# Kernel tuning notes

Hardware: AMD Instinct MI355X
Metric: run time of the kernel (lower is better)

Reference implementation:

```python
import jax, jax.numpy as jnp
from jax import lax

D_MODEL = 1024
BATCH = 16
SEQ = 4096
DEPTH = 1
DEC_BATCH = 32
DEC_SEQ = 64
PAST_LEN = 4096

CHUNK = 64
Q_BLOCK = 128
HEAD_DIM = 64
N_HEADS_A = 8
N_KV_A = 2
N_IDX_HEADS = 8
IDX_DIM = 64
TOPK_MAX = 256
N_HEADS_B = 8
MIX_WIDTH = (N_HEADS_A + N_HEADS_B) * HEAD_DIM
ROT_DIM = HEAD_DIM // 4
ROPE_THETA = 500000.0
D_FF = 2816
LN_EPS = 1e-5
ALPHA = (2.0 * DEPTH) ** 0.25
BETA = (8.0 * DEPTH) ** -0.25
COL_SIZES = (N_HEADS_A * HEAD_DIM, N_KV_A * HEAD_DIM, N_KV_A * HEAD_DIM,
             N_IDX_HEADS * IDX_DIM, IDX_DIM, N_IDX_HEADS,
             N_HEADS_B * HEAD_DIM, N_HEADS_B * HEAD_DIM, N_HEADS_B * HEAD_DIM, N_HEADS_B)
N_IN = sum(COL_SIZES)


def layer_norm(x, g, b):
    xf = x.astype(jnp.float32)
    mu = jnp.mean(xf, axis=-1, keepdims=True)
    var = jnp.mean(jnp.square(xf - mu), axis=-1, keepdims=True)
    return ((xf - mu) * lax.rsqrt(var + LN_EPS) * g.astype(jnp.float32) + b.astype(jnp.float32)).astype(x.dtype)


def swiglu(x, w_gate, w_up, w_down):
    return (jax.nn.silu(x @ w_gate) * (x @ w_up)) @ w_down


def macaron_half(x, g, b, w_gate, w_up, w_down):
    return layer_norm(ALPHA * x + 0.5 * swiglu(x, w_gate, w_up, w_down), g, b)


def partial_rope(x, pos):
    half = ROT_DIM // 2
    inv_freq = ROPE_THETA ** (-jnp.arange(half, dtype=jnp.float32) * 2.0 / ROT_DIM)
    ang = pos.astype(jnp.float32)[:, None] * inv_freq[None, :]
    cos = jnp.cos(ang)[None, :, None, :].astype(x.dtype)
    sin = jnp.sin(ang)[None, :, None, :].astype(x.dtype)
    x1 = x[..., :half]
    x2 = x[..., half:ROT_DIM]
    return jnp.concatenate([x1 * cos - x2 * sin, x2 * cos + x1 * sin, x[..., ROT_DIM:]], axis=-1)


def project(h, pos, w_in, b_f):
    B, T = h.shape[0], h.shape[1]
    z = h @ w_in
    parts = []
    off = 0
    for s in COL_SIZES:
        parts.append(z[..., off:off + s])
        off += s
    q_a, k_a, v_a, q_i, k_i, w_i, q_b, k_b, v_b, f_b = parts
    q_a = partial_rope(q_a.reshape(B, T, N_HEADS_A, HEAD_DIM), pos)
    k_a = partial_rope(k_a.reshape(B, T, N_KV_A, HEAD_DIM), pos)
    v_a = v_a.reshape(B, T, N_KV_A, HEAD_DIM)
    q_i = partial_rope(q_i.reshape(B, T, N_IDX_HEADS, IDX_DIM), pos)
    k_i = partial_rope(k_i.reshape(B, T, 1, IDX_DIM), pos)[:, :, 0]
    w_i = w_i * (N_IDX_HEADS ** -0.5)
    q_b = q_b.reshape(B, T, N_HEADS_B, HEAD_DIM)
    k_b = k_b.reshape(B, T, N_HEADS_B, HEAD_DIM)
    v_b = v_b.reshape(B, T, N_HEADS_B, HEAD_DIM)
    logf_b = jax.nn.log_sigmoid((f_b + b_f).astype(jnp.float32))
    return q_a, k_a, v_a, q_i, k_i, w_i, q_b, k_b, v_b, logf_b


def dsa_block(q, qi, wi, qpos, k, v, ki, k_sel):
    B, Tq = q.shape[0], q.shape[1]
    S = k.shape[1]
    rel = jax.nn.relu(jnp.einsum('bthi,bsi->bths', qi, ki) * (IDX_DIM ** -0.5))
    score = jnp.einsum('bth,bths->bts', wi, rel).astype(jnp.float32)
    qchunk = qpos // CHUNK
    admissible = (jnp.arange(S, dtype=jnp.int32) // CHUNK)[None, :] <= qchunk[:, None]
    score = jnp.where(admissible[None], score, -jnp.inf)
    _, idx = lax.top_k(score, k_sel)
    valid = (idx // CHUNK) <= qchunk[None, :, None]
    kg = jax.vmap(lambda kk, ii: kk[ii])(k, idx)
    vg = jax.vmap(lambda vv, ii: vv[ii])(v, idx)
    qg = q.reshape(B, Tq, N_KV_A, N_HEADS_A // N_KV_A, HEAD_DIM)
    logits = jnp.einsum('bthgd,btnhd->bthgn', qg, kg).astype(jnp.float32) * (HEAD_DIM ** -0.5)
    logits = jnp.where(valid[:, :, None, None, :], logits, -jnp.inf)
    p = jax.nn.softmax(logits, axis=-1).astype(v.dtype)
    o = jnp.einsum('bthgn,btnhd->bthgd', p, vg)
    return o.reshape(B, Tq, N_HEADS_A * HEAD_DIM)


def fox_block(q, cq, qpos, k, v, ck_t):
    B, Tq = q.shape[0], q.shape[1]
    S = k.shape[1]
    logits = jnp.einsum('bthd,bshd->bhts', q, k).astype(jnp.float32) * (HEAD_DIM ** -0.5)
    bias = jnp.transpose(cq, (0, 2, 1))[..., :, None] - ck_t[..., None, :]
    causal = jnp.arange(S, dtype=jnp.int32)[None, :] <= qpos[:, None]
    logits = jnp.where(causal, logits + bias, -jnp.inf)
    p = jax.nn.softmax(logits, axis=-1).astype(v.dtype)
    o = jnp.einsum('bhts,bshd->bthd', p, v)
    return o.reshape(B, Tq, N_HEADS_B * HEAD_DIM)


def mixer_prompt(q_a, k_a, v_a, q_i, k_i, w_i, q_b, k_b, v_b, logf_b):
    B, T = q_a.shape[0], q_a.shape[1]
    nb = T // Q_BLOCK
    k_sel = min(TOPK_MAX, T // 4)
    pos = jnp.arange(T, dtype=jnp.int32)
    cum = jnp.cumsum(logf_b, axis=1)
    ck_t = jnp.transpose(cum, (0, 2, 1))

    def blocks(a):
        return jnp.moveaxis(a.reshape((B, nb, Q_BLOCK) + a.shape[2:]), 1, 0)

    def body(xs):
        qa, qi, wi, qb, cq, qpos = xs
        oa = dsa_block(qa, qi, wi, qpos, k_a, v_a, k_i, k_sel)
        ob = fox_block(qb, cq, qpos, k_b, v_b, ck_t)
        return jnp.concatenate([oa, ob], axis=-1)

    out = lax.map(body, (blocks(q_a), blocks(q_i), blocks(w_i), blocks(q_b), blocks(cum),
                         pos.reshape(nb, Q_BLOCK)))
    return jnp.moveaxis(out, 0, 1).reshape(B, T, MIX_WIDTH)


def mixer_sample(q_a, k_a, v_a, q_i, k_i, w_i, q_b, k_b, v_b, logf_b, pos,
                 c_k_a, c_v_a, c_kidx, c_k_b, c_v_b, c_logf):
    past = c_k_a.shape[1]
    ka_all = jnp.concatenate([c_k_a, k_a], axis=1)
    va_all = jnp.concatenate([c_v_a, v_a], axis=1)
    ki_all = jnp.concatenate([c_kidx, k_i], axis=1)
    kb_all = jnp.concatenate([c_k_b, k_b], axis=1)
    vb_all = jnp.concatenate([c_v_b, v_b], axis=1)
    L = ka_all.shape[1]
    k_sel = min(TOPK_MAX, L // 4)
    cum = jnp.cumsum(jnp.concatenate([c_logf.astype(jnp.float32), logf_b], axis=1), axis=1)
    oa = dsa_block(q_a, q_i, w_i, pos, ka_all, va_all, ki_all, k_sel)
    ob = fox_block(q_b, cum[:, past:], pos, kb_all, vb_all, jnp.transpose(cum, (0, 2, 1)))
    return jnp.concatenate([oa, ob], axis=-1)


def setup_inputs(seed: int = 0) -> dict:
    key = jax.random.key(seed)
    ks = jax.random.split(key, 24)
    f32 = jnp.float32
    nrm = lambda k, shape, scale: jax.random.normal(k, shape, f32) * scale
    cache_rows = (DEPTH, DEC_BATCH, PAST_LEN)
    return {
        "x_prompt": nrm(ks[0], (BATCH, SEQ, D_MODEL), 1.0),
        "x_sample": nrm(ks[1], (DEC_BATCH, DEC_SEQ, D_MODEL), 1.0),
        "cache_k_a": nrm(ks[2], cache_rows + (N_KV_A, HEAD_DIM), 1.0),
        "cache_v_a": nrm(ks[3], cache_rows + (N_KV_A, HEAD_DIM), 1.0),
        "cache_kidx_a": nrm(ks[4], cache_rows + (IDX_DIM,), 1.0),
        "cache_k_b": nrm(ks[5], cache_rows + (N_HEADS_B, HEAD_DIM), 1.0),
        "cache_v_b": nrm(ks[6], cache_rows + (N_HEADS_B, HEAD_DIM), 1.0),
        "cache_logf_b": jax.nn.log_sigmoid(jax.random.uniform(ks[7], cache_rows + (N_HEADS_B,), f32, 1.0, 5.0)
                                           + nrm(ks[8], cache_rows + (N_HEADS_B,), 1.0)),
        "w_in": nrm(ks[9], (DEPTH, D_MODEL, N_IN), D_MODEL ** -0.5),
        "b_f": jax.random.uniform(ks[10], (DEPTH, N_HEADS_B), f32, 1.0, 5.0),
        "w_out": nrm(ks[11], (DEPTH, MIX_WIDTH, D_MODEL), BETA * MIX_WIDTH ** -0.5),
        "ln1_g": 1.0 + nrm(ks[12], (DEPTH, D_MODEL), 0.05),
        "ln1_b": nrm(ks[13], (DEPTH, D_MODEL), 0.02),
        "ffn1_w_gate": nrm(ks[14], (DEPTH, D_MODEL, D_FF), D_MODEL ** -0.5),
        "ffn1_w_up": nrm(ks[15], (DEPTH, D_MODEL, D_FF), D_MODEL ** -0.5),
        "ffn1_w_down": nrm(ks[16], (DEPTH, D_FF, D_MODEL), BETA * D_FF ** -0.5),
        "ln2_g": 1.0 + nrm(ks[17], (DEPTH, D_MODEL), 0.05),
        "ln2_b": nrm(ks[18], (DEPTH, D_MODEL), 0.02),
        "ln3_g": 1.0 + nrm(ks[19], (DEPTH, D_MODEL), 0.05),
        "ln3_b": nrm(ks[20], (DEPTH, D_MODEL), 0.02),
        "ffn2_w_gate": nrm(ks[21], (DEPTH, D_MODEL, D_FF), D_MODEL ** -0.5),
        "ffn2_w_up": nrm(ks[22], (DEPTH, D_MODEL, D_FF), D_MODEL ** -0.5),
        "ffn2_w_down": nrm(ks[23], (DEPTH, D_FF, D_MODEL), BETA * D_FF ** -0.5),
    }


def reference(x_prompt, x_sample, cache_k_a, cache_v_a, cache_kidx_a, cache_k_b, cache_v_b, cache_logf_b,
              w_in, b_f, w_out, ln1_g, ln1_b, ffn1_w_gate, ffn1_w_up, ffn1_w_down,
              ln2_g, ln2_b, ln3_g, ln3_b, ffn2_w_gate, ffn2_w_up, ffn2_w_down):
    seq = x_prompt.shape[1]
    dec_seq = x_sample.shape[1]
    past = cache_k_a.shape[2]
    pos_p = jnp.arange(seq, dtype=jnp.int32)
    pos_s = past + jnp.arange(dec_seq, dtype=jnp.int32)
    xp = x_prompt
    xs = x_sample
    rows_p = []
    rows_s = []
    for l in range(DEPTH):
        hp = macaron_half(xp, ln1_g[l], ln1_b[l], ffn1_w_gate[l], ffn1_w_up[l], ffn1_w_down[l])
        qa, ka, va, qi, ki, wi, qb, kb, vb, lfb = project(hp, pos_p, w_in[l], b_f[l])
        mp = mixer_prompt(qa, ka, va, qi, ki, wi, qb, kb, vb, lfb)
        hp = layer_norm(ALPHA * hp + mp @ w_out[l], ln2_g[l], ln2_b[l])
        xp = macaron_half(hp, ln3_g[l], ln3_b[l], ffn2_w_gate[l], ffn2_w_up[l], ffn2_w_down[l])
        rows_p.append((ka, va, ki, kb, vb, lfb))
        hs = macaron_half(xs, ln1_g[l], ln1_b[l], ffn1_w_gate[l], ffn1_w_up[l], ffn1_w_down[l])
        qa, ka, va, qi, ki, wi, qb, kb, vb, lfb = project(hs, pos_s, w_in[l], b_f[l])
        ms = mixer_sample(qa, ka, va, qi, ki, wi, qb, kb, vb, lfb, pos_s,
                          cache_k_a[l], cache_v_a[l], cache_kidx_a[l], cache_k_b[l], cache_v_b[l], cache_logf_b[l])
        hs = layer_norm(ALPHA * hs + ms @ w_out[l], ln2_g[l], ln2_b[l])
        xs = macaron_half(hs, ln3_g[l], ln3_b[l], ffn2_w_gate[l], ffn2_w_up[l], ffn2_w_down[l])
        rows_s.append((ka, va, ki, kb, vb, lfb))
    new_k_a_p, new_v_a_p, new_kidx_p, new_k_b_p, new_v_b_p, new_logf_p = [jnp.stack(a, axis=0) for a in zip(*rows_p)]
    new_k_a_s, new_v_a_s, new_kidx_s, new_k_b_s, new_v_b_s, new_logf_s = [jnp.stack(a, axis=0) for a in zip(*rows_s)]
    y_prompt = xp
    y_sample = xs
    return (y_prompt, y_sample,
            new_k_a_p, new_v_a_p, new_kidx_p, new_k_b_p, new_v_b_p, new_logf_p,
            new_k_a_s, new_v_a_s, new_kidx_s, new_k_b_s, new_v_b_s, new_logf_s)
```

## Files before the change

kernel.hip:

```cpp
#include <hip/hip_runtime.h>
#include <hip/hip_cooperative_groups.h>
#include <cstdio>
#include <cstdint>
namespace cg = cooperative_groups;

constexpr int NP = 65536, NS = 2048, NTOK = NP + NS, DMODEL = 1024, DFF = 2816, NPROJ = 3072;
constexpr float ALPHA_RES = 1.189207115002721f;
constexpr float LNEPS = 1e-5f;
constexpr size_t O_YP = 0, O_YS = 67108864, O_KAP = 69206016, O_VAP = 77594624, O_KIP = 85983232, O_KBP = 90177536, O_VBP = 123731968,
                 O_LFP = 157286400, O_KAS = 157810688, O_VAS = 158072832, O_KIS = 158334976, O_KBS = 158466048, O_VBS = 159514624, O_LFS = 160563200;

namespace pg8 {
#define PG8_LAS __attribute__((address_space(3)))
typedef unsigned short bf16_t;
typedef short bf16x8 __attribute__((ext_vector_type(8)));
typedef float f32x4 __attribute__((ext_vector_type(4)));
typedef unsigned u32x4 __attribute__((ext_vector_type(4)));
constexpr int BM = 256, BK = 64, HALF = 128, HTB = HALF * BK * 2  , STAGE_BYTES = 8 * HTB, NXCD = 8, WGM = 8;

__host__ __device__ __forceinline__ int lds_byte(int r, int c) { const int st = (r >> 4) * 2 + (c >> 5), rr = r & 15, cc = c & 31, ob = rr * 64 + cc * 2; return st * 1024 + (ob ^ (((ob >> 9) & 1) << 5)); }
__host__ __device__ __forceinline__ void stage_rc(int b, int& R, int& C) { const int st = b / 1024, sb = b % 1024, swz = sb ^ (((sb >> 9) & 1) << 5); R = (st >> 1) * 16 + swz / 64; C = (st & 1) * 32 + (swz % 64) / 2; }
__host__ __device__ __forceinline__ int perm32(int rho) { const int n = rho >> 4, i = rho & 15; return 8 * (i >> 2) + 4 * n + (i & 3); }

struct Unit { int pm, pn; };
// ... 218 lines not shown
                for (int m = 0; m < 4; ++m)
#pragma unroll
                    for (int n = 0; n < 2; ++n) acc[a][b][m][n] = (f32x4){0.f, 0.f, 0.f, 0.f};
        cur = nxt; cA = nA; cB = nB; ++ui;
        if constexpr (ALIGN_EPI) { if (wr == 1) PG8_BAR; }
    }
    PG8_WAIT_V(0);
    if constexpr (!ALIGN_EPI) { if (wr == 0) PG8_BAR; }
    PG8_BAR;
    if constexpr (Epi::AFTER_DRAIN) { E.fused(acc, cur, wr, wc, fr, fq, lds, wid, lane); S.done(cur); }
#undef PG8_SA
#undef PG8_SB
#undef PG8_STAGE
#undef PG8_LDA
#undef PG8_LDB
#undef PG8_MMA
#undef PG8_WAIT_V
#undef PG8_WAIT_L
#undef PG8_BAR
#undef PG8_SCHED
}
}

#define LAS __attribute__((address_space(3)))
typedef unsigned short bf16_t;
typedef short bf16x8 __attribute__((ext_vector_type(8)));
typedef short s16x4 __attribute__((ext_vector_type(4)));
typedef float f32x4 __attribute__((ext_vector_type(4)));
typedef float f32x16 __attribute__((ext_vector_type(16)));
typedef unsigned u32x4 __attribute__((ext_vector_type(4)));
typedef unsigned u32x2 __attribute__((ext_vector_type(2)));
typedef LAS const char* lds_cptr;
typedef LAS char* lds_ptr;
using pg8::cvt_pk_bf16;

constexpr size_t MiB = 1u << 20;
constexpr size_t WS_CTL = 0, WS_ROPE = 1 * MiB, WS_W1C = 2 * MiB, WS_W1D = 14 * MiB, WS_W2C = 20 * MiB, WS_W2D = 32 * MiB, WS_WIN = 38 * MiB, WS_WOUT = 44 * MiB,
                 WS_WI = 46 * MiB, WS_CUMP = 51 * MiB, WS_CUMS = 53 * MiB, WS_BMS = 58 * MiB, WS_BMP = 60 * MiB, WS_XB = 92 * MiB, WS_H1B = 224 * MiB, WS_MIX = 356 * MiB,
                 WS_ACT = 488 * MiB, WS_KIC = 860 * MiB, WS_END = 876 * MiB;
constexpr int BMS_W = 66;
constexpr int LDS_BYTES = 147456;

#define BAR_LDS() asm volatile("s_waitcnt lgkmcnt(0)\n\ts_barrier" ::: "memory")
namespace att {
constexpr float C2 = 0.125f * 1.4426950408889634f, LOG2E = 1.4426950408889634f;
constexpr int L_KV = 0, L_CKT = 32768, L_WSF = 33280, L_Q = 35328, L_OST = 36864, L_QST = 69632;
__device__ __forceinline__ int crow(int r, int hi) { return (r & 3) + 8 * (r >> 2) + 4 * hi; }
__device__ __forceinline__ s16x4 vtr(lds_cptr p) { typedef short v4i16_t __attribute__((ext_vector_type(4))); return __builtin_bit_cast(s16x4, __builtin_amdgcn_ds_read_tr16_b64_v4i16((LAS v4i16_t*)p)); }
__device__ __forceinline__ float xhalf_max(float m) { auto rr = __builtin_amdgcn_permlane32_swap(__float_as_uint(m), __float_as_uint(m), false, false); return fmaxf(__uint_as_float(rr[0]), __uint_as_float(rr[1])); }
__device__ __forceinline__ float xhalf_sum(float m) { auto rr = __builtin_amdgcn_permlane32_swap(__float_as_uint(m), __float_as_uint(m), false, false); return __uint_as_float(rr[0]) + __uint_as_float(rr[1]); }
__device__ __forceinline__ void qkt(f32x16& p0, f32x16& p1, lds_cptr Kslot, lds_cptr qst, int lane, int r32, int hi) {
    lds_cptr kb = Kslot + hi * 1024 + r32 * 16;
    bf16x8 b0[4], b1[4], q[4];
#pragma unroll
    for (int d0 = 0; d0 < 4; ++d0) { b0[d0] = *(const LAS bf16x8*)(kb + d0 * 2048); b1[d0] = *(const LAS bf16x8*)(kb + d0 * 2048 + 512); q[d0] = *(const LAS bf16x8*)(qst + d0 * 1024 + lane * 16); }
    __builtin_amdgcn_sched_barrier(0);
#pragma unroll
    for (int d0 = 0; d0 < 4; ++d0) { p0 = __builtin_amdgcn_mfma_f32_32x32x16_bf16(b0[d0], q[d0], p0, 0, 0, 0); p1 = __builtin_amdgcn_mfma_f32_32x32x16_bf16(b1[d0], q[d0], p1, 0, 0, 0); }
}
__device__ __forceinline__ void pv(f32x16* o, lds_cptr vp, const u32x4* pw) {
    s16x4 lo[2][4], hi[2][4];
#pragma unroll
    for (int ks = 0; ks < 4; ++ks)
#pragma unroll
        for (int d0 = 0; d0 < 2; ++d0) { lo[d0][ks] = vtr(vp + d0 * 4096 + ks * 1024); hi[d0][ks] = vtr(vp + d0 * 4096 + ks * 1024 + 512); }
    __builtin_amdgcn_sched_barrier(0);
#pragma unroll
    for (int ks = 0; ks < 4; ++ks)
#pragma unroll
        for (int d0 = 0; d0 < 2; ++d0) {
            const bf16x8 b = (bf16x8){lo[d0][ks][0], lo[d0][ks][1], lo[d0][ks][2], lo[d0][ks][3], hi[d0][ks][0], hi[d0][ks][1], hi[d0][ks][2], hi[d0][ks][3]};
            o[d0] = __builtin_amdgcn_mfma_f32_32x32x16_bf16(__builtin_bit_cast(bf16x8, pw[ks]), b, o[d0], 0, 0, 0);
        }
}
struct WaveState { float m, l; f32x16 o[2]; };
__device__ __forceinline__ void ws_init(WaveState& s) { s.m = -INFINITY; s.l = 0.f; s.o[0] = f32x16{}; s.o[1] = f32x16{}; }
__device__ __forceinline__ void softmax_pv(WaveState& s, f32x16& p0, f32x16& p1, lds_cptr Vslot, LAS float* wsf, int lane, int r32, int hi) {
    float ra = fmaxf(p0[0], p1[0]), rb = fmaxf(p0[1], p1[1]);
#pragma unroll
    for (int r = 2; r < 16; r += 2) { ra = fmaxf(fmaxf(ra, p0[r]), p1[r]); rb = fmaxf(fmaxf(rb, p0[r + 1]), p1[r + 1]); }
    const float rm = xhalf_max(fmaxf(ra, rb));
    const float mn = fmaxf(s.m, rm), ms = (mn == -INFINITY) ? 0.f : mn;
    const float alpha = __builtin_amdgcn_exp2f(s.m - ms);
    float sa = 0.f, sb = 0.f;
#pragma unroll
    for (int r = 0; r < 16; ++r) { p0[r] = __builtin_amdgcn_exp2f(p0[r] - ms); p1[r] = __builtin_amdgcn_exp2f(p1[r] - ms); sa += p0[r]; sb += p1[r]; }
    s.l = s.l * alpha + (sa + sb); s.m = mn;
    if (__any(alpha != 1.0f)) {
        if (hi == 0) wsf[r32] = alpha;
#pragma unroll
        for (int j = 0; j < 4; ++j) { const f32x4 a = *(const LAS f32x4*)(wsf + 8 * j + 4 * hi);
#pragma unroll
            for (int i = 0; i < 4; ++i) { s.o[0][4 * j + i] *= a[i]; s.o[1][4 * j + i] *= a[i]; } }
    }
    u32x4 pw[4];
#pragma unroll
    for (int k = 0; k < 2; ++k) {
        pw[k]     = (u32x4){cvt_pk_bf16(p0[8 * k], p0[8 * k + 1]), cvt_pk_bf16(p0[8 * k + 2], p0[8 * k + 3]), cvt_pk_bf16(p0[8 * k + 4], p0[8 * k + 5]), cvt_pk_bf16(p0[8 * k + 6], p0[8 * k + 7])};
        pw[2 + k] = (u32x4){cvt_pk_bf16(p1[8 * k], p1[8 * k + 1]), cvt_pk_bf16(p1[8 * k + 2], p1[8 * k + 3]), cvt_pk_bf16(p1[8 * k + 4], p1[8 * k + 5]), cvt_pk_bf16(p1[8 * k + 6], p1[8 * k + 7])};
    }
    lds_cptr vp = Vslot + ((lane >> 4) & 1) * 32 + (lane & 3) * 8 + (4 * hi + ((lane & 15) >> 2)) * 64;
    pv(s.o, vp, pw);
}
__device__ __forceinline__ u32x4 pack8(f32x4 a, f32x4 b) { return (u32x4){cvt_pk_bf16(a[0], a[1]), cvt_pk_bf16(a[2], a[3]), cvt_pk_bf16(b[0], b[1]), cvt_pk_bf16(b[2], b[3])}; }
__device__ __forceinline__ void wave_store(WaveState& s, bf16_t* outp, LAS float* wsf, LAS bf16_t* stg, int lane, int r32, int hi) {
    const float lt = xhalf_sum(s.l);
    if (hi == 0) wsf[r32] = __builtin_amdgcn_rcpf(lt);
#pragma unroll
    for (int j = 0; j < 4; ++j) { const f32x4 a = *(const LAS f32x4*)(wsf + 8 * j + 4 * hi);
#pragma unroll
        for (int i = 0; i < 4; ++i) { const int r = 4 * j + i, orow = crow(r, hi);
            stg[orow * 64 + r32] = (bf16_t)(cvt_pk_bf16(s.o[0][r] * a[i], 0.f) & 0xffffu); stg[orow * 64 + 32 + r32] = (bf16_t)(cvt_pk_bf16(s.o[1][r] * a[i], 0.f) & 0xffffu); } }
#pragma unroll
    for (int i = 0; i < 4; ++i) { const int row = i * 8 + (lane >> 3), ch = lane & 7; const u32x4 v = *(const LAS u32x4*)(stg + row * 64 + ch * 8); *(u32x4*)(outp + (size_t)row * DMODEL + ch * 8) = v; }
}

struct SharedUnit {
    int NT, ncache; const float* Kc; const float* Vc; int pc; const bf16_t* Kn; const bf16_t* Vn; int pn;
    const bf16_t* qrow;
    bf16_t* outp;
    const float* ck; int qpos_w;
    const unsigned long long* bm;
    int ncw;
    int t0, dt;
};
template <int MODE> __device__ __forceinline__ void run_shared(const SharedUnit& U, lds_ptr lds) {
    const int tid = threadIdx.x, lane = tid & 63, r32 = lane & 31, hi = lane >> 5, wid = __builtin_amdgcn_readfirstlane(tid >> 6);
    LAS float* wsf = (LAS float*)(lds + L_WSF) + wid * 64; LAS bf16_t* stg = (LAS bf16_t*)(lds + L_OST) + wid * 2048;
    lds_ptr qst = lds + L_QST + wid * 4096;
#pragma unroll
    for (int d0 = 0; d0 < 4; ++d0) { const u32x4 w = *(const u32x4*)(U.qrow + d0 * 16 + hi * 8); u32x4 o;
#pragma unroll
        for (int i = 0; i < 4; ++i) o[i] = cvt_pk_bf16(__uint_as_float(w[i] << 16) * C2, __uint_as_float(w[i] & 0xffff0000u) * C2);
        *(LAS u32x4*)(qst + d0 * 1024 + lane * 16) = o; }
    WaveState st; ws_init(st);
    const int vkey = 16 * (wid & 3) + (lane >> 2), vd = (wid >> 2) * 32 + (lane & 3) * 8;
    f32x4 ak0, ak1, av0, av1, bk0, bk1, bv0, bv1; float ack = 0.f, bck = 0.f; unsigned long long abm = 0ull, bbm = 0ull, bmw0 = 0ull, bmw1 = 0ull;
#define SH_LOAD(S, i) do { const int t_ = tl; tl += U.dt; \
        if (t_ < U.ncache) { const float* kp = U.Kc + (size_t)(t_ * 64 + lane) * U.pc + wid * 8; const float* vp = U.Vc + (size_t)(t_ * 64 + vkey) * U.pc + vd; \
            S##k0 = *(const f32x4*)kp; S##k1 = *(const f32x4*)(kp + 4); S##v0 = *(const f32x4*)vp; S##v1 = *(const f32x4*)(vp + 4); } \
        else { const int tt = t_ - U.ncache; S##k0 = *(const f32x4*)(U.Kn + (size_t)(tt * 64 + lane) * U.pn + wid * 8); S##v0 = *(const f32x4*)(U.Vn + (size_t)(tt * 64 + vkey) * U.pn + vd); } \
        if (MODE == 0) { if (tid < 64) S##ck = U.ck[t_ * 64 + tid]; } else S##bm = U.bm[t_]; } while (0)
#define SH_WRITE(S, i, buf) do { const int t_ = tw; tw += U.dt; u32x4 kw, vw; \
        if (t_ < U.ncache) { kw = pack8(S##k0, S##k1); vw = pack8(S##v0, S##v1); } else { kw = __builtin_bit_cast(u32x4, S##k0); vw = __builtin_bit_cast(u32x4, S##v0); } \
        *(LAS u32x4*)(lds + L_KV + (buf) * 16384 + tid * 16) = kw; *(LAS u32x4*)(lds + L_KV + (buf) * 16384 + 8192 + tid * 16) = vw; \
        if (MODE == 0) { if (tid < 64) ((LAS float*)(lds + L_CKT))[(buf) * 64 + tid] = -S##ck * LOG2E; } else bmw##buf = S##bm; } while (0)
#define SH_COMPUTE(i, buf) do { const int t_ = tc; tc += U.dt; bool skip = wid >= U.ncw, partial = false; int qrel = 0; \
        if (MODE == 0) { const int k0 = t_ * 64; skip = skip || (k0 > U.qpos_w + 31); partial = k0 + 63 > U.qpos_w; qrel = U.qpos_w + r32 - k0; } \
        if (!skip) { f32x16 p0, p1; lds_cptr Ks = lds + L_KV + (buf) * 16384; \
            if (MODE == 0) { const LAS float* ckt = (const LAS float*)(lds + L_CKT) + (buf) * 64; \
                _Pragma("unroll") for (int j = 0; j < 4; ++j) { const f32x4 c0 = *(const LAS f32x4*)(ckt + 8 * j + 4 * hi), c1 = *(const LAS f32x4*)(ckt + 32 + 8 * j + 4 * hi); \
                    _Pragma("unroll") for (int e = 0; e < 4; ++e) { p0[4 * j + e] = c0[e]; p1[4 * j + e] = c1[e]; } } } \
            else { p0 = f32x16{}; p1 = f32x16{}; } \
            qkt(p0, p1, Ks, qst, lane, r32, hi); \
            if (MODE == 0) { if (partial) { _Pragma("unroll") for (int r = 0; r < 16; ++r) { const int kv = crow(r, hi); if (kv > qrel) p0[r] = -INFINITY; if (kv + 32 > qrel) p1[r] = -INFINITY; } } } \
            else { const int w0 = (int)((unsigned)bmw##buf >> (4 * hi)), w1 = (int)((unsigned)(bmw##buf >> 32) >> (4 * hi)); \
                _Pragma("unroll") for (int r = 0; r < 16; ++r) { const unsigned m0 = (unsigned)__builtin_amdgcn_sbfe(w0, (r & 3) + 8 * (r >> 2), 1), m1 = (unsigned)__builtin_amdgcn_sbfe(w1, (r & 3) + 8 * (r >> 2), 1); \
                    p0[r] = __uint_as_float((__float_as_uint(p0[r]) & m0) | (0xff800000u & ~m0)); p1[r] = __uint_as_float((__float_as_uint(p1[r]) & m1) | (0xff800000u & ~m1)); } } \
            softmax_pv(st, p0, p1, Ks + 8192, wsf, lane, r32, hi); } } while (0)
    int tl = U.t0, tw = U.t0, tc = U.t0;
    SH_LOAD(a, 0); if (U.NT > 1) SH_LOAD(b, 1);
    SH_WRITE(a, 0, 0);
    BAR_LDS();
    for (int i = 0; i < U.NT; i += 2) {
        if (i + 2 < U.NT) SH_LOAD(a, i + 2);
        SH_COMPUTE(i, 0);
        if (i + 1 < U.NT) SH_WRITE(b, i + 1, 1);
        BAR_LDS();
        if (i + 1 >= U.NT) break;
        if (i + 3 < U.NT) SH_LOAD(b, i + 3);
// ... 142 lines not shown
    const int nblk = (N + 31) / 32, kb = item / nblk, nb = item % nblk, k0 = 64 * kb, n0 = 32 * nb;
    const int col = n0 + (lane & 31);
#pragma unroll 8
    for (int i = 0; i < 32; ++i) { const int kk = 2 * i + (lane >> 5); scr[kk * 33 + (lane & 31)] = (col < N) ? W[(size_t)(k0 + kk) * N + col] : 0.f; }
    asm volatile("s_waitcnt lgkmcnt(0)" ::: "memory");
    const int c = lane & 7;
#pragma unroll
    for (int j = 0; j < 4; ++j) { const int n = (lane >> 3) + 8 * j; const LAS float* s = scr + (8 * c) * 33 + n;
        if (n0 + n < N) { u32x4 o; o.x = cvt_pk_bf16(s[0 * 33], s[1 * 33]); o.y = cvt_pk_bf16(s[2 * 33], s[3 * 33]); o.z = cvt_pk_bf16(s[4 * 33], s[5 * 33]); o.w = cvt_pk_bf16(s[6 * 33], s[7 * 33]);
            *(u32x4*)(WT + (size_t)maprow<MAP>(n0 + n) * K + k0 + 8 * c) = o; } }
    asm volatile("s_waitcnt lgkmcnt(0)" ::: "memory");
}
__device__ __forceinline__ void ln_finish(const u32x4 w0, const u32x4 w1, const float* g, const float* bta, bf16_t* ob, float* of, int lane) {
    f32x4 v[4]; float s = 0.f;
    v[0] = (f32x4){__uint_as_float(w0.x << 16), __uint_as_float(w0.x & 0xffff0000u), __uint_as_float(w0.y << 16), __uint_as_float(w0.y & 0xffff0000u)};
    v[1] = (f32x4){__uint_as_float(w0.z << 16), __uint_as_float(w0.z & 0xffff0000u), __uint_as_float(w0.w << 16), __uint_as_float(w0.w & 0xffff0000u)};
    v[2] = (f32x4){__uint_as_float(w1.x << 16), __uint_as_float(w1.x & 0xffff0000u), __uint_as_float(w1.y << 16), __uint_as_float(w1.y & 0xffff0000u)};
    v[3] = (f32x4){__uint_as_float(w1.z << 16), __uint_as_float(w1.z & 0xffff0000u), __uint_as_float(w1.w << 16), __uint_as_float(w1.w & 0xffff0000u)};
#pragma unroll
    for (int j = 0; j < 4; ++j) s += (v[j].x + v[j].y) + (v[j].z + v[j].w);
    const float mean = wave_sum(s) * (1.f / DMODEL); float s2 = 0.f;
#pragma unroll
    for (int j = 0; j < 4; ++j) { v[j] = v[j] - mean; s2 += (v[j].x * v[j].x + v[j].y * v[j].y) + (v[j].z * v[j].z + v[j].w * v[j].w); }
    const float rstd = 1.f / sqrtf(wave_sum(s2) * (1.f / DMODEL) + LNEPS);
#pragma unroll
    for (int j = 0; j < 2; ++j) { const int c0 = 8 * lane + 512 * j;
        const f32x4 y0 = v[2 * j] * rstd * *(const f32x4*)(g + c0) + *(const f32x4*)(bta + c0), y1 = v[2 * j + 1] * rstd * *(const f32x4*)(g + c0 + 4) + *(const f32x4*)(bta + c0 + 4);
        if (ob) { u32x4 w; w.x = cvt_pk_bf16(y0.x, y0.y); w.y = cvt_pk_bf16(y0.z, y0.w); w.z = cvt_pk_bf16(y1.x, y1.y); w.w = cvt_pk_bf16(y1.z, y1.w); *(u32x4*)(ob + c0) = w; }
        if (of) { *(f32x4*)(of + c0) = y0; *(f32x4*)(of + c0 + 4) = y1; } }
}
__device__ __forceinline__ void ln_phase(const bf16_t* T, const float* g, const float* b, bf16_t* ob, float* of, int gw, int ngw, int lane) {
    for (int r0 = gw; r0 < NTOK; r0 += 4 * ngw) {
        u32x4 w0[4], w1[4];
#pragma unroll
        for (int k = 0; k < 4; ++k) { const int r = (r0 + k * ngw < NTOK) ? r0 + k * ngw : r0; const u32x4* p = (const u32x4*)(T + (size_t)r * DMODEL); w0[k] = p[lane]; w1[k] = p[lane + 64]; }
#pragma unroll
        for (int k = 0; k < 4; ++k) { const int r = r0 + k * ngw; if (r < NTOK) ln_finish(w0[k], w1[k], g, b, ob ? ob + (size_t)r * DMODEL : ob, of ? of + (size_t)r * DMODEL : of, lane); }
    }
}
__device__ __forceinline__ float logsigmoidf(float x) {
    const float y = __builtin_amdgcn_exp2f(-1.4426950408889634f * fabsf(x));
    const float l = (y < 1e-3f) ? y * (1.0f - y * (0.5f - y * 0.33333334f)) : 0.6931471805599453f * __builtin_amdgcn_logf(1.0f + y);
    return fminf(x, 0.f) - l;
}
__device__ __forceinline__ void cumsum_batch(const float* cache, int ncache, const float* fr, float* lo, const float* bfp, int per, float* dst, int lane) {
    const int st = lane * per, L = 64 * per;
    const f32x4 b0 = *(const f32x4*)bfp, b1 = *(const f32x4*)(bfp + 4);
    f32x4 s0 = {0.f, 0.f, 0.f, 0.f}, s1 = {0.f, 0.f, 0.f, 0.f};
#define CS_GET(e, v0, v1) do { if ((e) < ncache) { const float* p_ = cache + (size_t)(e) * 8; v0 = *(const f32x4*)p_; v1 = *(const f32x4*)(p_ + 4); } \
        else { const float* p_ = fr + (size_t)((e) - ncache) * 16; v0 = *(const f32x4*)p_ + b0; v1 = *(const f32x4*)(p_ + 4) + b1; \
            _Pragma("unroll") for (int q_ = 0; q_ < 4; ++q_) { v0[q_] = logsigmoidf(v0[q_]); v1[q_] = logsigmoidf(v1[q_]); } } } while (0)
    for (int i = 0; i < per; i += 8) {
        f32x4 v0[8], v1[8];
#pragma unroll
        for (int k = 0; k < 8; ++k) { const int e = st + ((i + k < per) ? i + k : per - 1); CS_GET(e, v0[k], v1[k]); }
#pragma unroll
        for (int k = 0; k < 8; ++k) if (i + k < per) { s0 += v0[k]; s1 += v1[k]; }
    }
    f32x4 i0 = s0, i1 = s1;
#pragma unroll
    for (int o = 1; o < 64; o <<= 1) {
#pragma unroll
        for (int q = 0; q < 4; ++q) { const float t0 = __shfl(i0[q], (lane - o) & 63), t1 = __shfl(i1[q], (lane - o) & 63); if (lane >= o) { i0[q] += t0; i1[q] += t1; } } }
    f32x4 r0 = i0 - s0, r1 = i1 - s1;
    for (int i = 0; i < per; i += 8) {
        f32x4 v0[8], v1[8];
#pragma unroll
        for (int k = 0; k < 8; ++k) { const int e = st + ((i + k < per) ? i + k : per - 1); CS_GET(e, v0[k], v1[k]); }
#pragma unroll
        for (int k = 0; k < 8; ++k) if (i + k < per) { const int e = st + i + k; r0 += v0[k]; r1 += v1[k];
            if (e >= ncache) { float* o_ = lo + (size_t)(e - ncache) * 8; *(f32x4*)o_ = v0[k]; *(f32x4*)(o_ + 4) = v1[k]; }
#pragma unroll
            for (int q = 0; q < 4; ++q) { dst[(size_t)q * L + e] = r0[q]; dst[(size_t)(q + 4) * L + e] = r1[q]; } }
    }
#undef CS_GET
}
__device__ __forceinline__ void sincos_small(double r, double& sn, double& cs) {
    const double r2 = r * r; double s = 1.0, c = 1.0;
#pragma unroll
    for (int k = 12; k >= 1; --k) { s = 1.0 - s * r2 / (double)((2 * k) * (2 * k + 1)); c = 1.0 - c * r2 / (double)((2 * k - 1) * (2 * k)); }
    sn = s * r; cs = c;
}

struct Args { const float* in[23]; float* out; unsigned char* ws; int ph_lo, ph_hi; };
constexpr int NPHASE = 12;
#define PROBE_R5 1
#define PROBE_R6 1

__global__ void __launch_bounds__(512, 2) mega(Args a) {
    extern __shared__ __attribute__((aligned(16))) unsigned char lds_raw[];
    LAS unsigned char* lds = (LAS unsigned char*)lds_raw;
    cg::grid_group grid = cg::this_grid();
    const int tid = threadIdx.x, lane = tid & 63, wid = __builtin_amdgcn_readfirstlane(tid >> 6);
    const int G = gridDim.x, gw = blockIdx.x * 8 + wid, ngw = G * 8;
    unsigned char* ws = a.ws; float* out = a.out;
#define ctl  ((unsigned*)(ws + WS_CTL))
#define ROPE ((float*)(ws + WS_ROPE))
#define W1C  ((bf16_t*)(ws + WS_W1C))
#define W1D  ((bf16_t*)(ws + WS_W1D))
#define W2C  ((bf16_t*)(ws + WS_W2C))
#define W2D  ((bf16_t*)(ws + WS_W2D))
#define WIN  ((bf16_t*)(ws + WS_WIN))
#define WOUT ((bf16_t*)(ws + WS_WOUT))
#define WI   ((float*)(ws + WS_WI))
#define CUMP ((float*)(ws + WS_CUMP))
#define CUMS ((float*)(ws + WS_CUMS))
#define BMS  ((unsigned long long*)(ws + WS_BMS))
#define BMP  ((unsigned long long*)(ws + WS_BMP))
#define XB   ((bf16_t*)(ws + WS_XB))
#define H1B  ((bf16_t*)(ws + WS_H1B))
#define MIX  ((bf16_t*)(ws + WS_MIX))
#define ACT  ((bf16_t*)(ws + WS_ACT))
#define Z    ACT
#define QA   (Z)
#define KA   (Z + (size_t)NTOK * 512)
#define VA   (Z + (size_t)NTOK * 640)
#define QI   (Z + (size_t)NTOK * 768)
#define KI   (Z + (size_t)NTOK * 1280)
#define QB   (Z + (size_t)NTOK * 1344)
#define KB   (Z + (size_t)NTOK * 1856)
#define VB   (Z + (size_t)NTOK * 2368)
#define H2B  XB
#define KIC  ((bf16_t*)(ws + WS_KIC))
    bf16_t* T = (bf16_t*)(ws + WS_END);
#define IN(k) (a.ph_lo <= (k) && (k) < a.ph_hi)
#define SEAM(k) do { if (IN(k) && IN((k) + 1)) grid.sync(); } while (0)

    if (IN(0)) {
        if (blockIdx.x == 0 && tid < 64) ctl[tid] = 0u;
        LAS float* scr = (LAS float*)(lds + wid * 16384);
        constexpr int I_G = 16 * 88, I_D = 44 * 32, I_IN = 16 * 91, I_O = 16 * 32, NIT = 6 * I_G + I_IN + I_O;
        for (int it = gw; it < NIT; it += ngw) {
            int r = it;
            if (r < I_G) { transpose_item<1>(a.in[13], 1024, DFF, W1C, scr, r, lane); continue; } r -= I_G;
            if (r < I_G) { transpose_item<2>(a.in[14], 1024, DFF, W1C, scr, r, lane); continue; } r -= I_G;
            if (r < I_D) { transpose_item<0>(a.in[15], DFF, 1024, W1D, scr, r, lane); continue; } r -= I_D;
            if (r < I_G) { transpose_item<1>(a.in[20], 1024, DFF, W2C, scr, r, lane); continue; } r -= I_G;
            if (r < I_G) { transpose_item<2>(a.in[21], 1024, DFF, W2C, scr, r, lane); continue; } r -= I_G;
            if (r < I_D) { transpose_item<0>(a.in[22], DFF, 1024, W2D, scr, r, lane); continue; } r -= I_D;
            if (r < I_IN) { transpose_item<3>(a.in[8], 1024, 2896, WIN, scr, r, lane); continue; } r -= I_IN;
            transpose_item<0>(a.in[10], 1024, 1024, WOUT, scr, r, lane);
        }
        const int gt = blockIdx.x * 512 + tid, ngt = G * 512;
        for (int i = gt; i < (NPROJ - 2896) * 1024 / 8; i += ngt) ((u32x4*)(WIN + (size_t)2896 * 1024))[i] = (u32x4){0u, 0u, 0u, 0u};
#pragma unroll 4
        for (int i = gt; i < NTOK * 128; i += ngt) {
            const int r = i >> 7, c8 = (i & 127) * 8; const float* src = (r < NP) ? a.in[0] + (size_t)r * 1024 + c8 : a.in[1] + (size_t)(r - NP) * 1024 + c8;
            ((u32x4*)XB)[i] = att::pack8(*(const f32x4*)src, *(const f32x4*)(src + 4)); }
#pragma unroll 4
        for (int i = gt; i < 32 * 4096 * 8; i += ngt) { const float* src = a.in[4] + (size_t)i * 8; ((u32x4*)KIC)[i] = att::pack8(*(const f32x4*)src, *(const f32x4*)(src + 4)); }
        for (int i = gt; i < 4160 * 8; i += ngt) {
            const int pos = i >> 3, f = i & 7;
            const double invd = (f == 0) ? 1.0 : (f == 1) ? 0.19392274474868576 : (f == 2) ? 0.03760603093086393 : (f == 3) ? 0.007292664737217109 : (f == 4) ? 0.001414213562373095
                              : (f == 5) ? 0.0002742481756762073 : (f == 6) ? 5.318295896944988e-05 : 1.031338537721246e-05;
            const float ang = (float)pos * (float)invd;
            const double ad = (double)ang, n = __builtin_rint(ad * 0.15915494309189535), rr = (ad - n * 6.283185307179586) - n * 2.4492935982947064e-16;
            double sn, cs; sincos_small(rr, sn, cs);
            ROPE[pos * 16 + f] = (float)cs; ROPE[pos * 16 + 8 + f] = (float)sn; }
    }
    SEAM(0);
    if (IN(1)) { pg8::Gemm g{XB, W1C, NTOK, 2 * DFF, 1024}; pg8::StaticOrder S; S.init(NTOK, 2 * DFF, G, (int)blockIdx.x); pg8::EpiSwiglu E{ACT};
        pg8::gemm_phase<pg8::EpiSwiglu, pg8::StaticOrder, true, true>(lds, g, S, E); }
    SEAM(1);
    if (IN(2)) { pg8::Gemm g{ACT, W1D, NTOK, 1024, DFF}; pg8::StaticOrder S; S.init(NTOK, 1024, G, (int)blockIdx.x); pg8::EpiRes<false> E{a.in[0], a.in[1], nullptr, T, 0.5f};
        pg8::gemm_phase<pg8::EpiRes<false>, pg8::StaticOrder, true, true>(lds, g, S, E); }
    SEAM(2);
    if (IN(3)) ln_phase(T, a.in[11], a.in[12], H1B, nullptr, gw, ngw, lane);
    SEAM(3);
    if (IN(4)) { pg8::Gemm g{H1B, WIN, NTOK, NPROJ, 1024}; pg8::StaticOrder S; S.init(NTOK, NPROJ, G, (int)blockIdx.x); pg8::EpiProj E{Z, WI, ROPE, out};
        pg8::gemm_phase<pg8::EpiProj, pg8::StaticOrder, true, true>(lds, g, S, E); }
    SEAM(4);
    if (IN(5)) for (int rep = 0; rep < PROBE_R5; ++rep) {
        if (rep) grid.sync();
        if (wid == 0 && blockIdx.x < 48) {
            const int s = (int)blockIdx.x;
            if (s < 16) cumsum_batch(a.in[7], 0, WI + (size_t)s * 4096 * 16 + 8, out + O_LFP + (size_t)s * 4096 * 8, a.in[9], 64, CUMP + (size_t)s * 8 * 4096, lane);
            else { const int b = s - 16; cumsum_batch(a.in[7] + (size_t)b * 4096 * 8, 4096, WI + (size_t)(NP + b * 64) * 16 + 8, out + O_LFS + (size_t)b * 64 * 8, a.in[9], 65, CUMS + (size_t)b * 8 * 4160, lane); }
        }
        const idx::Ptrs P{QI, KI, KIC, WI, BMP, BMS};
        LAS unsigned* qw = (LAS unsigned*)(lds + idx::L_QW);
        unsigned* ctr = ctl + (rep ? 2 : 0); unsigned unext = 0u;
        if (tid == 0) *qw = atomicAdd(ctr, 1u);
        BAR_LDS();
        for (;;) {
            const int u = (int)*qw; if (u >= 8448) break;
            if (tid == 0) unext = atomicAdd(ctr, 1u);
            if (u < 256) idx::run_unit(true, u >> 3, 0, u & 7, P, (lds_ptr)lds);
            else { const int j = u - 256, rem = j & 127; idx::run_unit(false, rem >> 3, 63 - (j >> 7), rem & 7, P, (lds_ptr)lds); }
            if (tid == 0) *qw = unext;
            BAR_LDS();
        }
    }
    SEAM(5);
    if (IN(6)) for (int rep = 0; rep < PROBE_R6; ++rep) {
        if (rep) grid.sync();
        const int r32 = lane & 31;
        for (int k = 0;; ++k) {
            const int u = k * G + ((k & 1) ? (G - 1 - (int)blockIdx.x) : (int)blockIdx.x); if (u >= 64 + 4352) break;
            att::SharedUnit U{}; U.ncw = 8; U.t0 = 0; U.dt = 1; U.Kc = a.in[2]; U.Vc = a.in[3]; U.pc = 128; U.Kn = KA; U.Vn = VA; U.pn = 128; U.ck = CUMP; U.bm = BMP;
            const int i = u - 64, grp = i / 17, w17 = i % 17;
            if (u < 64) {
                const int b = u >> 1, kvh = u & 1, g = wid & 3, half = wid >> 2, tokw = NP + b * 64 + 32 * half;
                U.NT = 65; U.ncache = 64; U.Kc = a.in[2] + (size_t)b * 4096 * 128 + kvh * 64; U.Vc = a.in[3] + (size_t)b * 4096 * 128 + kvh * 64; U.pc = 128;
                U.Kn = KA + (size_t)(NP + b * 64) * 128 + kvh * 64; U.Vn = VA + (size_t)(NP + b * 64) * 128 + kvh * 64; U.pn = 128;
                U.qrow = QA + (size_t)(tokw + r32) * 512 + (kvh * 4 + g) * 64; U.outp = MIX + (size_t)tokw * DMODEL + (kvh * 4 + g) * 64;
                U.bm = BMS + (size_t)(b * 64 + 32 * half + r32) * BMS_W;
                att::run_shared<1>(U, (lds_ptr)lds);
            } else if (w17 == 16) {
                const int b = grp >> 3, h = grp & 7, cwv = wid < 2 ? wid : 0, tokw = NP + b * 64 + 32 * cwv;
                U.ncw = 2; U.NT = 65; U.ncache = 64; U.Kc = a.in[5] + (size_t)b * 4096 * 512 + h * 64; U.Vc = a.in[6] + (size_t)b * 4096 * 512 + h * 64; U.pc = 512;
                U.Kn = KB + (size_t)(NP + b * 64) * 512 + h * 64; U.Vn = VB + (size_t)(NP + b * 64) * 512 + h * 64; U.pn = 512;
                U.qrow = QB + (size_t)(tokw + r32) * 512 + h * 64; U.outp = MIX + (size_t)tokw * DMODEL + 512 + h * 64;
                U.ck = CUMS + (size_t)(b * 8 + h) * 4160; U.qpos_w = 4096 + 32 * cwv; { int dt_ = -1; asm volatile("" : "+s"(dt_)); U.t0 = 64; U.dt = dt_; }
                att::run_shared<0>(U, (lds_ptr)lds);
            } else {
                int p = grp * 16 + w17, L = 64;
                for (; L > 1; --L) { const int n = 32 + ((L & 3) == 0 ? 128 : 0); if (p < n) break; p -= n; }
                if ((L & 3) == 0 && p < 128) {
                    const int b = p >> 3, h = p & 7, qb = L / 4 - 1, tokw = b * 4096 + 256 * qb + 32 * wid;
                    U.NT = 4 * (qb + 1); U.ncache = 0; U.Kn = KB + (size_t)b * 4096 * 512 + h * 64; U.Vn = VB + (size_t)b * 4096 * 512 + h * 64; U.pn = 512;
                    U.qrow = QB + (size_t)(tokw + r32) * 512 + h * 64; U.outp = MIX + (size_t)tokw * DMODEL + 512 + h * 64;
                    U.ck = CUMP + (size_t)(b * 8 + h) * 4096; U.qpos_w = 256 * qb + 32 * wid; { int dt_ = -1; asm volatile("" : "+s"(dt_)); U.t0 = U.NT - 1; U.dt = dt_; }
                    att::run_shared<0>(U, (lds_ptr)lds);
                } else {
                    if ((L & 3) == 0) p -= 128;
                    const int b = p >> 1, kvh = p & 1, c = L - 1, g = wid & 3, half = wid >> 2, tokw = b * 4096 + 64 * c + 32 * half;
                    U.NT = c + 1; U.ncache = 0; U.Kn = KA + (size_t)b * 4096 * 128 + kvh * 64; U.Vn = VA + (size_t)b * 4096 * 128 + kvh * 64; U.pn = 128;
                    U.qrow = QA + (size_t)(tokw + r32) * 512 + (kvh * 4 + g) * 64; U.outp = MIX + (size_t)tokw * DMODEL + (kvh * 4 + g) * 64;
                    U.bm = BMP + (size_t)(tokw + r32) * 64;
                    att::run_shared<1>(U, (lds_ptr)lds);
                }
            }
            BAR_LDS();
        }
    }
    SEAM(6);
    if (IN(7)) { pg8::Gemm g{MIX, WOUT, NTOK, 1024, 1024}; pg8::StaticOrder S; S.init(NTOK, 1024, G, (int)blockIdx.x); pg8::EpiRes<true> E{nullptr, nullptr, H1B, T, 1.0f};
        pg8::gemm_phase<pg8::EpiRes<true>, pg8::StaticOrder, true, true>(lds, g, S, E); }
    SEAM(7);
    if (IN(8)) ln_phase(T, a.in[16], a.in[17], H2B, nullptr, gw, ngw, lane);
    SEAM(8);
    if (IN(9)) { pg8::Gemm g{H2B, W2C, NTOK, 2 * DFF, 1024}; pg8::StaticOrder S; S.init(NTOK, 2 * DFF, G, (int)blockIdx.x); pg8::EpiSwiglu E{ACT};
        pg8::gemm_phase<pg8::EpiSwiglu, pg8::StaticOrder, true, true>(lds, g, S, E); }
    SEAM(9);
    if (IN(10)) { pg8::Gemm g{ACT, W2D, NTOK, 1024, DFF}; pg8::StaticOrder S; S.init(NTOK, 1024, G, (int)blockIdx.x); pg8::EpiRes<true> E{nullptr, nullptr, H2B, T, 0.5f};
        pg8::gemm_phase<pg8::EpiRes<true>, pg8::StaticOrder, true, true>(lds, g, S, E); }
    SEAM(10);
    if (IN(11)) ln_phase(T, a.in[18], a.in[19], nullptr, out, gw, ngw, lane);
#undef IN
#undef SEAM
}

#ifndef MK_SPLIT
#define MK_SPLIT 0
#endif
extern "C" void kernel_launch(void* const* d_in, const int* in_sizes, int n_in, void* d_out, int out_size, void* d_ws, size_t ws_size, hipStream_t stream) {
    static int grid = 0;
    if (grid == 0) {
        if (n_in != 23 || ws_size < WS_END + 132 * MiB) { fprintf(stderr, "kernel_launch: bad inputs (n_in %d, ws %zu, need %zu)\n", n_in, ws_size, (size_t)WS_END); grid = -1; return; }
        int dev = 0, cus = 0, per_cu = 0;
        hipGetDevice(&dev); hipDeviceGetAttribute(&cus, hipDeviceAttributeMultiprocessorCount, dev);
        if (hipFuncSetAttribute((const void*)mega, hipFuncAttributeMaxDynamicSharedMemorySize, LDS_BYTES) != hipSuccess) { fprintf(stderr, "hipFuncSetAttribute failed\n"); grid = -1; return; }
        hipOccupancyMaxActiveBlocksPerMultiprocessor(&per_cu, (const void*)mega, 512, LDS_BYTES);
        if (per_cu < 1) { fprintf(stderr, "occupancy query says %d blocks per CU\n", per_cu); per_cu = 1; }
        (void)hipGetLastError();
        grid = cus;
    }
    if (grid < 0) return;
    Args a{};
    for (int i = 0; i < 23; ++i) a.in[i] = (const float*)d_in[i];
    a.out = (float*)d_out; a.ws = (unsigned char*)d_ws;
#if MK_SPLIT
    for (int p = 0; p < NPHASE; ++p) { a.ph_lo = p; a.ph_hi = p + 1; void* args[] = {&a};
        hipError_t e = hipLaunchCooperativeKernel((const void*)mega, dim3(grid), dim3(512), args, LDS_BYTES, stream);
        if (e != hipSuccess) { fprintf(stderr, "cooperative launch failed: %s\n", hipGetErrorString(e)); return; } }
#else
    a.ph_lo = 0; a.ph_hi = NPHASE; void* args[] = {&a};
    hipError_t e = hipLaunchCooperativeKernel((const void*)mega, dim3(grid), dim3(512), args, LDS_BYTES, stream);
    if (e != hipSuccess) fprintf(stderr, "cooperative launch failed: %s (grid %d)\n", hipGetErrorString(e), grid);
#endif
}
```

Baseline: 5.355 ms.

## Replace grid.sync seams with hierarchical per-XCD atomic barrier and vectorize softmax exp

Adds a two-level barrier. Blocks first count arrivals per XCD, then one representative per XCD joins a top-level counter. This replaces cooperative grid.sync at every phase seam except the first. The control area is zeroed with a memset before each launch. The softmax exponent loop is also rewritten with 2-wide float vectors for the subtract and accumulate. The aim is cheaper global synchronization, at the cost of custom spin/timeout logic and an extra memset launch per call.

```diff
diff --git a/kernel.hip b/kernel.hip
--- a/kernel.hip
+++ b/kernel.hip
@@ -324,10 +324,15 @@
     const float rm = xhalf_max(fmaxf(ra, rb));
     const float mn = fmaxf(s.m, rm), ms = (mn == -INFINITY) ? 0.f : mn;
     const float alpha = __builtin_amdgcn_exp2f(s.m - ms);
-    float sa = 0.f, sb = 0.f;
-#pragma unroll
-    for (int r = 0; r < 16; ++r) { p0[r] = __builtin_amdgcn_exp2f(p0[r] - ms); p1[r] = __builtin_amdgcn_exp2f(p1[r] - ms); sa += p0[r]; sb += p1[r]; }
-    s.l = s.l * alpha + (sa + sb); s.m = mn;
+    typedef float f32x2v __attribute__((ext_vector_type(2)));
+    f32x2v sa = {0.f, 0.f}, sb = {0.f, 0.f}; const f32x2v ms2 = {ms, ms};
+#pragma unroll
+    for (int r = 0; r < 16; r += 2) {
+        f32x2v a = (f32x2v){p0[r], p0[r + 1]} - ms2, b = (f32x2v){p1[r], p1[r + 1]} - ms2;
+        a.x = __builtin_amdgcn_exp2f(a.x); a.y = __builtin_amdgcn_exp2f(a.y); b.x = __builtin_amdgcn_exp2f(b.x); b.y = __builtin_amdgcn_exp2f(b.y);
+        p0[r] = a.x; p0[r + 1] = a.y; p1[r] = b.x; p1[r + 1] = b.y; sa += a; sb += b; }
+    sa += sb;
+    s.l = s.l * alpha + (sa.x + sa.y); s.m = mn;
     if (__any(alpha != 1.0f)) {
         if (hi == 0) wsf[r32] = alpha;
 #pragma unroll
@@ -636,6 +641,74 @@
     sn = s * r; cs = c;
 }
 
+#define XB_TMO      128
+#define XB_XCNT(j)  (256  + 64 * (j))
+#define XB_XSUB(j)  (1280 + 64 * (j))
+#define XB_XGEN(j)  (2304 + 64 * (j))
+#define XB_TOP      3328
+#define XB_TOPGEN   3392
+#define XCD_BAR_WORDS 3456
+#define XB_SPIN_CAP (1u << 18)
+
+__device__ __forceinline__ unsigned xb_ld(unsigned* p)              { return __hip_atomic_load(p, __ATOMIC_RELAXED, __HIP_MEMORY_SCOPE_AGENT); }
+__device__ __forceinline__ unsigned xb_add(unsigned* p, unsigned v) { return __hip_atomic_fetch_add(p, v, __ATOMIC_RELAXED, __HIP_MEMORY_SCOPE_AGENT); }
+__device__ __forceinline__ unsigned xb_xcc_id() { return (unsigned)__builtin_amdgcn_s_getreg((3 << 11) | 20) & 0xFu; }
+#define XB_SPIN(cond, bar) do { unsigned _sp = 0; while (cond) { __builtin_amdgcn_s_sleep(1); \
+    if ((++_sp & 255u) == 0u) { if (xb_ld(&(bar)[XB_TMO])) break; if (_sp > XB_SPIN_CAP) { atomicAdd(&(bar)[XB_TMO], 1u); break; } } } } while (0)
+
+struct XcdBarrier {
+    unsigned* bar; unsigned x;
+    volatile LAS unsigned* st;
+};
+
+__device__ __forceinline__ XcdBarrier xcd_barrier_post(unsigned* bar, volatile LAS unsigned* st) {
+    XcdBarrier b; b.bar = bar; b.x = xb_xcc_id(); b.st = st;
+    if (threadIdx.x == 0) (void)xb_add(&bar[XB_XCNT(b.x)], 1u);
+    return b;
+}
+__device__ __forceinline__ void xcd_barrier_complete(unsigned* bar, unsigned x, unsigned& nloc, unsigned& nx) {
+    const unsigned G = gridDim.x * gridDim.y * gridDim.z;
+    unsigned sum, cnt, mine, sp = 0u;
+    for (;;) {
+        sum = 0u; cnt = 0u; mine = 0u;
+#pragma unroll
+        for (unsigned j = 0; j < 16; ++j) { const unsigned c = xb_ld(&bar[XB_XCNT(j)]); sum += c; cnt += (c > 0u) ? 1u : 0u; mine = (j == x) ? c : mine; }
+        if (sum == G) break;
+        __builtin_amdgcn_s_sleep(1);
+        if ((++sp & 255u) == 0u) { if (xb_ld(&bar[XB_TMO])) break; if (sp > XB_SPIN_CAP) { atomicAdd(&bar[XB_TMO], 1u); break; } }
+    }
+    nloc = mine > 0u ? mine : 1u; nx = cnt > 0u ? cnt : 1u;
+}
+
+__device__ __forceinline__ void xcd_barrier(const XcdBarrier& b) {
+    asm volatile("s_waitcnt vmcnt(0)" ::: "memory");
+    __syncthreads();
+    if (threadIdx.x == 0) {
+        unsigned* bar = b.bar;
+        __builtin_amdgcn_s_waitcnt(0);
+        unsigned nloc = b.st[0], nx = b.st[1];
+        if (nloc == 0u) { xcd_barrier_complete(bar, b.x, nloc, nx); b.st[0] = nloc; b.st[1] = nx; }
+        const unsigned old = xb_add(&bar[XB_XSUB(b.x)], 1u);
+        const unsigned gen = old / nloc;
+        if (old + 1u == (gen + 1u) * nloc) {
+            __builtin_amdgcn_fence(__ATOMIC_RELEASE, "agent");
+            asm volatile("s_waitcnt vmcnt(0)" ::: "memory");
+            const unsigned og = xb_add(&bar[XB_TOP], 1u);
+            const unsigned tg = og / nx;
+            if (og + 1u == (tg + 1u) * nx) xb_add(&bar[XB_TOPGEN], 1u);
+            else XB_SPIN(xb_ld(&bar[XB_TOPGEN]) == tg, bar);
+            __builtin_amdgcn_fence(__ATOMIC_ACQUIRE, "agent");
+            xb_add(&bar[XB_XGEN(b.x)], 1u);
+            asm volatile("s_waitcnt vmcnt(0)" ::: "memory");
+        } else {
+            XB_SPIN(xb_ld(&bar[XB_XGEN(b.x)]) == gen, bar);
+            __builtin_amdgcn_fence(__ATOMIC_ACQUIRE, "agent");
+            asm volatile("s_waitcnt vmcnt(0)" ::: "memory");
+        }
+    }
+    __syncthreads();
+}
+
 struct Args { const float* in[23]; float* out; unsigned char* ws; int ph_lo, ph_hi; };
 constexpr int NPHASE = 12;
 #define PROBE_R5 1
@@ -645,6 +718,10 @@
     extern __shared__ __attribute__((aligned(16))) unsigned char lds_raw[];
     LAS unsigned char* lds = (LAS unsigned char*)lds_raw;
     cg::grid_group grid = cg::this_grid();
+    volatile LAS unsigned* xbst = (volatile LAS unsigned*)(lds + LDS_BYTES - 64);
+    if (threadIdx.x < 2) xbst[threadIdx.x] = 0u;
+    __syncthreads();
+    XcdBarrier xbar = xcd_barrier_post((unsigned*)(a.ws + WS_CTL) + 4096, xbst);
     const int tid = threadIdx.x, lane = tid & 63, wid = __builtin_amdgcn_readfirstlane(tid >> 6);
     const int G = gridDim.x, gw = blockIdx.x * 8 + wid, ngw = G * 8;
     unsigned char* ws = a.ws; float* out = a.out;
@@ -678,7 +755,7 @@
 #define KIC  ((bf16_t*)(ws + WS_KIC))
     bf16_t* T = (bf16_t*)(ws + WS_END);
 #define IN(k) (a.ph_lo <= (k) && (k) < a.ph_hi)
-#define SEAM(k) do { if (IN(k) && IN((k) + 1)) grid.sync(); } while (0)
+#define SEAM(k) do { if (IN(k) && IN((k) + 1)) { if ((k) == 0) grid.sync(); else xcd_barrier(xbar); } } while (0)
 
     if (IN(0)) {
         if (blockIdx.x == 0 && tid < 64) ctl[tid] = 0u;
@@ -821,6 +898,7 @@
         grid = cus;
     }
     if (grid < 0) return;
+    if (hipMemsetAsync((char*)d_ws + WS_CTL, 0, 65536, stream) != hipSuccess) { fprintf(stderr, "kernel_launch: hipMemsetAsync failed\n"); return; }
     Args a{};
     for (int i = 0; i < 23; ++i) a.in[i] = (const float*)d_in[i];
     a.out = (float*)d_out; a.ws = (unsigned char*)d_ws;
```

After: 5.291 ms. About the same (-1.2%).
